# Kernel optimization log

Hardware: AMD Instinct MI355X
Metric: run time of the kernel (lower is better)

Reference implementation:

```python
import jax, jax.numpy as jnp
from jax import lax

D_MODEL = 1024
BATCH = 16
SEQ = 2048
DEPTH = 4
DEC_BATCH = 32
DEC_SEQ = 32
PAST_LEN = 4096

CHUNK = 64
Q_BLOCK = 128
GMLP_CHUNK = 128
D_A = D_MODEL // 4
N_A_HEADS = 4
A_HEAD = D_A // N_A_HEADS
D_B = D_MODEL // 2
N_B_HEADS = 8
V_DIM = D_B // N_B_HEADS
NOPE_DIM = 64
ROPE_DIM = 32
Q_LORA = 384
KV_LORA = 256
ROPE_THETA = 10000.0
ATTN_SCALE = (NOPE_DIM + ROPE_DIM) ** -0.5
D_C = D_MODEL // 4
N_C_BLOCKS = 4
C_HEAD = D_C // N_C_BLOCKS
LRU_CONV = 4
LRU_C = 8.0
D_MIX = D_A + D_B + D_C
IN_SPLITS = (D_A, D_A, Q_LORA, KV_LORA, ROPE_DIM, D_C, D_C)
D_IN = sum(IN_SPLITS)
D_FF = 2816
FFN_CONV = 3
ALPHA = (2.0 * DEPTH) ** 0.25
BETA = (8.0 * DEPTH) ** -0.25
LN_EPS = 1e-5
RMS_EPS = 1e-6


def _split_points(sizes):
    pts, acc = [], 0
    for s in sizes[:-1]:
        acc += s
        pts.append(acc)
    return pts


def layer_norm(x, g, b):
    xf = x.astype(jnp.float32)
    mu = jnp.mean(xf, axis=-1, keepdims=True)
    var = jnp.mean(jnp.square(xf - mu), axis=-1, keepdims=True)
    return ((xf - mu) * lax.rsqrt(var + LN_EPS) * g + b).astype(x.dtype)


def rms_norm(x, g):
    xf = x.astype(jnp.float32)
    ms = jnp.mean(jnp.square(xf), axis=-1, keepdims=True)
    return (xf * lax.rsqrt(ms + RMS_EPS) * g).astype(x.dtype)


def apply_rope(x, pos):
    r = x.shape[-1]
    inv = 1.0 / (ROPE_THETA ** (jnp.arange(0, r, 2, dtype=jnp.float32) / r))
    ang = pos.astype(jnp.float32)[:, None] * inv[None, :]
    cos = jnp.cos(ang)[None, :, None, :]
    sin = jnp.sin(ang)[None, :, None, :]
    xf = x.astype(jnp.float32)
    x1, x2 = xf[..., : r // 2], xf[..., r // 2:]
    return jnp.concatenate([x1 * cos - x2 * sin, x1 * sin + x2 * cos], axis=-1).astype(x.dtype)


def causal_dwconv(x, prev, w, b):
    k = w.shape[0]
    t = x.shape[1]
    xp = jnp.concatenate([prev.astype(x.dtype), x], axis=1)
    y = b + xp[:, 0:t] * w[0]
    for j in range(1, k):
        y = y + xp[:, j:j + t] * w[j]
    return y, xp[:, t:]


def gmlp_spatial_gate(u, v, w_s, b_s):
    bsz, t, _ = v.shape
    ln = min(t, GMLP_CHUNK)
    n = t // ln
    w = jnp.tril(w_s[:, :ln, :ln])
    vb = v.reshape(bsz, n, ln, N_A_HEADS, A_HEAD)
    s = jnp.einsum('hij,bnjhd->bnihd', w, vb) + b_s[:, :ln].T[None, None, :, :, None]
    return u * s.reshape(bsz, t, D_A)


def mla_prompt_attention(q_nope, q_rope, k_nope, k_rope, v):
    bsz, t, h, _ = q_nope.shape
    nb = t // Q_BLOCK
    kchunk = jnp.arange(t) // CHUNK
    neg = jnp.finfo(jnp.float32).min

    def block(args):
        qn, qr, qc = args
        s = (jnp.einsum('bqhd,bkhd->bhqk', qn, k_nope)
             + jnp.einsum('bqhr,bkr->bhqk', qr, k_rope)).astype(jnp.float32) * ATTN_SCALE
        s = jnp.where(kchunk[None, :] <= qc[:, None], s, neg)
        p = jax.nn.softmax(s, axis=-1).astype(v.dtype)
        return jnp.einsum('bhqk,bkhd->bqhd', p, v)

    qn_b = q_nope.reshape(bsz, nb, Q_BLOCK, h, NOPE_DIM).swapaxes(0, 1)
    qr_b = q_rope.reshape(bsz, nb, Q_BLOCK, h, ROPE_DIM).swapaxes(0, 1)
    qc_b = (jnp.arange(t) // CHUNK).reshape(nb, Q_BLOCK)
    out = lax.map(block, (qn_b, qr_b, qc_b))
    return out.swapaxes(0, 1).reshape(bsz, t, h, V_DIM)


def mla_sample_attention(q_nope, q_rope, c_all, kr_all, w_uk, w_uv):
    q_lat = jnp.einsum('bqhd,chd->bqhc', q_nope, w_uk)
    s = (jnp.einsum('bqhc,bkc->bhqk', q_lat, c_all)
         + jnp.einsum('bqhr,bkr->bhqk', q_rope, kr_all)).astype(jnp.float32) * ATTN_SCALE
    p = jax.nn.softmax(s, axis=-1).astype(c_all.dtype)
    o_lat = jnp.einsum('bhqk,bkc->bqhc', p, c_all)
    return jnp.einsum('bqhc,chd->bqhd', o_lat, w_uv)


def linear_recurrence(a, b, h0):
    def combine(left, right):
        a1, b1 = left
        a2, b2 = right
        return a1 * a2, a2 * b1 + b2
    a_cum, b_cum = lax.associative_scan(combine, (a, b), axis=1)
    h = a_cum * h0[:, None, :] + b_cum
    return h, h[:, -1]


def trunk_layer(x, pos, lp, lat_cache, kr_cache, lru_conv_prev, lru_h0, ffn_conv_prev):
    bsz, t, _ = x.shape
    z = x @ lp['w_in']
    u, v, cq, ckv, kr, xc_in, gate_c = jnp.split(z, _split_points(IN_SPLITS), axis=-1)

    u = jax.nn.gelu(u)
    v = jax.nn.gelu(v)
    a_out = gmlp_spatial_gate(u, v, lp['gmlp_w_s'], lp['gmlp_b_s'])

    cq_n = rms_norm(cq, lp['mla_q_norm_g'])
    q = (cq_n @ lp['mla_w_uq']).reshape(bsz, t, N_B_HEADS, NOPE_DIM + ROPE_DIM)
    q_nope = q[..., :NOPE_DIM]
    q_rope = apply_rope(q[..., NOPE_DIM:], pos)
    ckv_n = rms_norm(ckv, lp['mla_kv_norm_g'])
    kr_rot = apply_rope(kr[:, :, None, :], pos)[:, :, 0, :]
    if lat_cache is None:
        k_nope = jnp.einsum('btc,chd->bthd', ckv_n, lp['mla_w_uk'])
        v_b = jnp.einsum('btc,chd->bthd', ckv_n, lp['mla_w_uv'])
        b_out = mla_prompt_attention(q_nope, q_rope, k_nope, kr_rot, v_b)
    else:
        c_all = jnp.concatenate([lat_cache.astype(ckv_n.dtype), ckv_n], axis=1)
        kr_all = jnp.concatenate([kr_cache.astype(kr_rot.dtype), kr_rot], axis=1)
        b_out = mla_sample_attention(q_nope, q_rope, c_all, kr_all, lp['mla_w_uk'], lp['mla_w_uv'])

    xc, lru_conv_new = causal_dwconv(xc_in, lru_conv_prev, lp['lru_conv_w'], lp['lru_conv_b'])
    xb = xc.reshape(bsz, t, N_C_BLOCKS, C_HEAD)
    r = jax.nn.sigmoid(jnp.einsum('btnd,nde->btne', xb, lp['lru_w_r']).reshape(bsz, t, D_C) + lp['lru_b_r'])
    ig = jax.nn.sigmoid(jnp.einsum('btnd,nde->btne', xb, lp['lru_w_i']).reshape(bsz, t, D_C) + lp['lru_b_i'])
    log_a = -LRU_C * r.astype(jnp.float32) * jax.nn.softplus(-lp['lru_lam'].astype(jnp.float32))
    a = jnp.exp(log_a)
    b_in = jnp.sqrt(-jnp.expm1(2.0 * log_a)) * (ig * xc).astype(jnp.float32)
    h, h_last = linear_recurrence(a, b_in, lru_h0.astype(jnp.float32))
    c_out = h.astype(x.dtype) * jax.nn.gelu(gate_c)

    mix = jnp.concatenate([a_out, b_out.reshape(bsz, t, D_B), c_out], axis=-1) @ lp['w_o']
    x = layer_norm(ALPHA * x + mix, lp['ln1_g'], lp['ln1_b'])

    up = x @ lp['ffn_w_up']
    upc, ffn_conv_new = causal_dwconv(up, ffn_conv_prev, lp['ffn_conv_w'], lp['ffn_conv_b'])
    g_ff, val = upc[..., :D_FF], upc[..., D_FF:]
    f = (jax.nn.gelu(g_ff) * val) @ lp['ffn_w_down']
    x = layer_norm(ALPHA * x + f, lp['ln2_g'], lp['ln2_b'])
    return x, v, ckv_n, kr_rot, lru_conv_new, h_last.astype(x.dtype), ffn_conv_new


def setup_inputs(seed: int = 0) -> dict:
    key = jax.random.key(seed)
    ks = iter(jax.random.split(key, 40))
    f32 = jnp.float32

    def nrm(shape, scale):
        return jax.random.normal(next(ks), shape, f32) * scale

    u = jax.random.uniform(next(ks), (DEPTH, D_C), f32, minval=0.9, maxval=0.999)
    a_base = u ** (1.0 / LRU_C)
    lam = jnp.log(a_base) - jnp.log1p(-a_base)
    return {
        'x_prompt': nrm((BATCH, SEQ, D_MODEL), 1.0),
        'x_sample': nrm((DEC_BATCH, DEC_SEQ, D_MODEL), 1.0),
        'cache_kv_latent': nrm((DEPTH, DEC_BATCH, PAST_LEN, KV_LORA), 1.0),
        'cache_k_rope': nrm((DEPTH, DEC_BATCH, PAST_LEN, ROPE_DIM), 1.0),
        'state_lru_h': nrm((DEPTH, DEC_BATCH, D_C), 0.5),
        'state_lru_conv': nrm((DEPTH, DEC_BATCH, LRU_CONV - 1, D_C), 1.0),
        'state_ffn_conv': nrm((DEPTH, DEC_BATCH, FFN_CONV - 1, 2 * D_FF), 1.0),
        'ln1_g': 1.0 + nrm((DEPTH, D_MODEL), 0.02),
        'ln1_b': nrm((DEPTH, D_MODEL), 0.02),
        'ln2_g': 1.0 + nrm((DEPTH, D_MODEL), 0.02),
        'ln2_b': nrm((DEPTH, D_MODEL), 0.02),
        'w_in': nrm((DEPTH, D_MODEL, D_IN), D_MODEL ** -0.5),
        'w_o': nrm((DEPTH, D_MIX, D_MODEL), BETA * D_MIX ** -0.5),
        'gmlp_w_s': nrm((DEPTH, N_A_HEADS, GMLP_CHUNK, GMLP_CHUNK), GMLP_CHUNK ** -0.5),
        'gmlp_b_s': 1.0 + nrm((DEPTH, N_A_HEADS, GMLP_CHUNK), 0.02),
        'mla_q_norm_g': 1.0 + nrm((DEPTH, Q_LORA), 0.02),
        'mla_w_uq': nrm((DEPTH, Q_LORA, N_B_HEADS * (NOPE_DIM + ROPE_DIM)), Q_LORA ** -0.5),
        'mla_kv_norm_g': 1.0 + nrm((DEPTH, KV_LORA), 0.02),
        'mla_w_uk': nrm((DEPTH, KV_LORA, N_B_HEADS, NOPE_DIM), KV_LORA ** -0.5),
        'mla_w_uv': nrm((DEPTH, KV_LORA, N_B_HEADS, V_DIM), KV_LORA ** -0.5),
        'lru_conv_w': nrm((DEPTH, LRU_CONV, D_C), LRU_CONV ** -0.5),
        'lru_conv_b': nrm((DEPTH, D_C), 0.01),
        'lru_w_r': nrm((DEPTH, N_C_BLOCKS, C_HEAD, C_HEAD), C_HEAD ** -0.5),
        'lru_b_r': nrm((DEPTH, D_C), 0.01),
        'lru_w_i': nrm((DEPTH, N_C_BLOCKS, C_HEAD, C_HEAD), C_HEAD ** -0.5),
        'lru_b_i': nrm((DEPTH, D_C), 0.01),
        'lru_lam': lam,
        'ffn_w_up': nrm((DEPTH, D_MODEL, 2 * D_FF), D_MODEL ** -0.5),
        'ffn_conv_w': nrm((DEPTH, FFN_CONV, 2 * D_FF), FFN_CONV ** -0.5),
        'ffn_conv_b': nrm((DEPTH, 2 * D_FF), 0.01),
        'ffn_w_down': nrm((DEPTH, D_FF, D_MODEL), BETA * D_FF ** -0.5),
    }


def reference(x_prompt, x_sample, cache_kv_latent, cache_k_rope, state_lru_h, state_lru_conv,
              state_ffn_conv, ln1_g, ln1_b, ln2_g, ln2_b, w_in, w_o, gmlp_w_s, gmlp_b_s,
              mla_q_norm_g, mla_w_uq, mla_kv_norm_g, mla_w_uk, mla_w_uv, lru_conv_w, lru_conv_b,
              lru_w_r, lru_b_r, lru_w_i, lru_b_i, lru_lam, ffn_w_up, ffn_conv_w, ffn_conv_b,
              ffn_w_down):
    bp, s_len, _ = x_prompt.shape
    t_len = x_sample.shape[1]
    past = cache_kv_latent.shape[2]
    pos_p = jnp.arange(s_len)
    pos_d = past + jnp.arange(t_len)
    zeros_lru_conv = jnp.zeros((bp, LRU_CONV - 1, D_C), x_prompt.dtype)
    zeros_lru_h = jnp.zeros((bp, D_C), x_prompt.dtype)
    zeros_ffn_conv = jnp.zeros((bp, FFN_CONV - 1, 2 * D_FF), x_prompt.dtype)

    xp, xd = x_prompt, x_sample
    p_lat, p_kr, p_h, p_lconv, p_fconv = [], [], [], [], []
    s_lat, s_kr, s_v, s_h, s_lconv, s_fconv = [], [], [], [], [], []
    for l in range(DEPTH):
# ... rest of the reference not shown
```

## Files before the change

kernel.hip:

```cpp
#include <hip/hip_runtime.h>
#include <hip/hip_cooperative_groups.h>
#include <cstdio>
#include <cstdint>
namespace cg = cooperative_groups;

typedef _Float16 h16;
typedef _Float16 h8 __attribute__((ext_vector_type(8)));
typedef _Float16 h4 __attribute__((ext_vector_type(4)));
typedef _Float16 h2 __attribute__((ext_vector_type(2)));
typedef float f4 __attribute__((ext_vector_type(4)));
typedef short s4v __attribute__((__vector_size__(8)));
#define LAS __attribute__((address_space(3)))
#define DEVI __device__ __forceinline__

constexpr int DM = 1024, NB = 16, SEQ = 2048, DEPTH = 4, DBATCH = 32, DSEQ = 32, PAST = 4096;
constexpr int MP = NB * SEQ, MS = DBATCH * DSEQ, MT = MP + MS;
constexpr int DIN = 1696, ZW = 1792, DFF = 2816, DFF2 = 5632;
constexpr int QW = 768, KW = 768, VW = 512, QLW = 2304, CSW = 2560, KNW = 288;
constexpr float ALPHA = 1.681792830507429f;
constexpr float QSCALE = 0.14724444f;
constexpr int NPOS = SEQ + DSEQ;

constexpr size_t O_Y = 0;
constexpr size_t O_PLAT = (size_t)MT * DM;
// ... 270 lines not shown
#pragma unroll
                for (int e = 0; e < 4; ++e) { const float rg = sigmoid_f(acc[r >> 2][0][r & 3][n][e] + vbr[n][e]), ig = sigmoid_f(acc[r >> 2][1][r & 3][n][e] + vbi[n][e]);
                    const float la = rg * vsp[n][e]; oa[e] = __builtin_amdgcn_exp2f(1.4426950408889634f * la); ob[e] = __builtin_amdgcn_sqrtf(one_minus_exp(2.f * la)) * (ig * (float)xv[n][r][e]); }
                *(f4*)(a + (size_t)row * 256 + ch) = oa; *(f4*)(b + (size_t)row * 256 + ch) = ob; } }
    }
};
struct EpiQlat {
    static constexpr bool PERM = true;
    h16* qlat;
    DEVI void operator()(const Acc& acc, const Unit& u, int wr, int wc, int fr, int fq) const {
#pragma unroll
        EPI_ROWS { const int row = u.pm * BM + ai * HALF + wr * 64 + m * 16 + fr;
#pragma unroll
            for (int bj = 0; bj < 2; ++bj) { const int c = bj * HALF + wc * 32 + fq * 8;
                *(h8*)(qlat + (size_t)row * QLW + u.pn * 288 + c) = pack8(acc[ai][bj][m][0] * QSCALE, acc[ai][bj][m][1] * QSCALE); } }
    }
};
struct EpiRes {
    static constexpr bool PERM = true;
    h16* xh; const float* pst; const float* g; const float* b; bool ln; float* ost;
    DEVI void operator()(const Acc& acc, const Unit& u, int wr, int wc, int fr, int fq) const {
        const int rowb = u.pm * BM + wr * 64 + fr, colb = u.pn * BM + wc * 32 + fq * 8, lane = fq * 16 + fr;
        f4 gv[4], bv[4]; float mean[8], rstd[8];
#pragma unroll
        for (int k = 0; k < 4; ++k) { const int col = colb + (k >> 1) * HALF + (k & 1) * 4; gv[k] = ln ? *(const f4*)(g + col) : (f4){1.f, 1.f, 1.f, 1.f}; bv[k] = ln ? *(const f4*)(b + col) : (f4){0.f, 0.f, 0.f, 0.f}; }
#pragma unroll
        for (int r = 0; r < 8; ++r) { mean[r] = 0.f; rstd[r] = 1.f;
            if (ln) { const int row = ROW_OF(r); const float sm = pst[2 * row], sq = pst[2 * row + 1]; mean[r] = sm * (1.f / DM); rstd[r] = rsqrtf(sq * (1.f / DM) - mean[r] * mean[r] + 1e-5f); } }
        h8 cur[2], nxt[2];
#pragma unroll
        for (int bj = 0; bj < 2; ++bj) cur[bj] = *(const h8*)(xh + (size_t)ROW_OF(0) * DM + colb + bj * HALF);
#pragma unroll
        for (int r = 0; r < 8; ++r) { const int row = ROW_OF(r);
            if (r < 7) {
#pragma unroll
                for (int bj = 0; bj < 2; ++bj) nxt[bj] = *(const h8*)(xh + (size_t)ROW_OF(r + 1) * DM + colb + bj * HALF); }
            float s1 = 0.f, s2 = 0.f;
#pragma unroll
            for (int bj = 0; bj < 2; ++bj) { f4 y[2];
#pragma unroll
                for (int n = 0; n < 2; ++n) { const int k = bj * 2 + n;
                    const f4 xv = (f4){(float)cur[bj][4 * n], (float)cur[bj][4 * n + 1], (float)cur[bj][4 * n + 2], (float)cur[bj][4 * n + 3]};
                    y[n] = ((xv - mean[r]) * rstd[r] * gv[k] + bv[k]) * ALPHA + acc[r >> 2][bj][r & 3][n];
                    s1 += (y[n][0] + y[n][1]) + (y[n][2] + y[n][3]); s2 += (y[n][0] * y[n][0] + y[n][1] * y[n][1]) + (y[n][2] * y[n][2] + y[n][3] * y[n][3]); }
                *(h8*)(xh + (size_t)row * DM + colb + bj * HALF) = pack8(y[0], y[1]); }
            s1 += shx(s1, 16, lane); s2 += shx(s2, 16, lane); s1 += shx(s1, 32, lane); s2 += shx(s2, 32, lane);
            if (fq == 0) { atomicAdd(ost + 2 * row, s1); atomicAdd(ost + 2 * row + 1, s2); }
#pragma unroll
            for (int bj = 0; bj < 2; ++bj) cur[bj] = nxt[bj]; }
    }
};
struct EpiUp {
    static constexpr bool PERM = true;
    h16* up; float* pfc; size_t sdelta; const float* st; const float* cv; const float* dv;
    DEVI void operator()(const Acc& acc, const Unit& u, int wr, int wc, int fr, int fq) const {
        const int rowb = u.pm * BM + wr * 64 + fr, colb = u.pn * BM + wc * 32 + fq * 8;
        float mean[8], rstd[8]; f4 c[2][2], d[2][2];
#pragma unroll
        for (int r = 0; r < 8; ++r) { const int row = ROW_OF(r); const float sm = st[2 * row], sq = st[2 * row + 1]; mean[r] = sm * (1.f / DM); rstd[r] = rsqrtf(sq * (1.f / DM) - mean[r] * mean[r] + 1e-5f); }
#pragma unroll
        for (int bj = 0; bj < 2; ++bj)
#pragma unroll
            for (int n = 0; n < 2; ++n) { c[bj][n] = *(const f4*)(cv + colb + bj * HALF + 4 * n); d[bj][n] = *(const f4*)(dv + colb + bj * HALF + 4 * n); }
#pragma unroll
        for (int r = 0; r < 8; ++r) { const int row = ROW_OF(r);
            bool has_st; size_t so;
            if (row < MP) { const int t = row & (SEQ - 1); has_st = t >= SEQ - 2; so = ((size_t)(row >> 11) * 2 + (t - (SEQ - 2))) * DFF2; }
            else { const int rs = row - MP, t = rs & 31; has_st = t >= DSEQ - 2; so = sdelta + ((size_t)(rs >> 5) * 2 + (t - (DSEQ - 2))) * DFF2; }
#pragma unroll
            for (int bj = 0; bj < 2; ++bj) { const int col = colb + bj * HALF;
                const f4 v0 = (acc[r >> 2][bj][r & 3][0] - c[bj][0] * mean[r]) * rstd[r] + d[bj][0], v1 = (acc[r >> 2][bj][r & 3][1] - c[bj][1] * mean[r]) * rstd[r] + d[bj][1];
                *(h8*)(up + (size_t)row * DFF2 + col) = pack8(v0, v1);
                if (has_st) { float* sp = pfc + so + col; *(f4*)sp = v0; *(f4*)(sp + 4) = v1; } } }
    }
};

template <int MODE>
DEVI void transpose_item(const float* W, int ldw, int nblk, h16* WT, int ldd, LAS float* scr, int item, int lane, const float* gs = nullptr, const float* bs = nullptr, float* csum = nullptr, float* dsum = nullptr) {
    const int kb = item / nblk, nb = item % nblk, k0 = 64 * kb, n0 = 32 * nb;
    int nsrc = n0 + (lane & 31);
    if (MODE == 1) { const int n = nsrc; if (n < 512) nsrc = (n >> 6) * 96 + (n & 63); else if (n < 640) nsrc = ((n - 512) >> 4) * 96 + 64 + ((n - 512) & 15); else nsrc = ((n - 640) >> 4) * 96 + 80 + ((n - 640) & 15); }
    float cs = 0.f, ds = 0.f;
#pragma unroll 8
    for (int i = 0; i < 32; ++i) { const int kk = 2 * i + (lane >> 5); float w = W[(size_t)(k0 + kk) * ldw + nsrc]; if (gs) { ds += bs[k0 + kk] * w; w *= gs[k0 + kk]; cs += w; } scr[kk * 33 + (lane & 31)] = w; }
    if (gs && csum) { atomicAdd(csum + nsrc, cs); atomicAdd(dsum + nsrc, ds); }
    __builtin_amdgcn_fence(__ATOMIC_RELEASE, "wavefront"); asm volatile("s_waitcnt lgkmcnt(0)" ::: "memory");
    const int c = lane & 7;
#pragma unroll
    for (int j = 0; j < 4; ++j) { const int n = (lane >> 3) + 8 * j; const LAS float* s = scr + (8 * c) * 33 + n;
        h8 o; o[0] = (h16)s[0 * 33]; o[1] = (h16)s[1 * 33]; o[2] = (h16)s[2 * 33]; o[3] = (h16)s[3 * 33]; o[4] = (h16)s[4 * 33]; o[5] = (h16)s[5 * 33]; o[6] = (h16)s[6 * 33]; o[7] = (h16)s[7 * 33];
        *(h8*)(WT + (size_t)(n0 + n) * ldd + k0 + 8 * c) = o; }
    asm volatile("s_waitcnt lgkmcnt(0)" ::: "memory");
}

template <int NKS, int NCT, int NQS, int KSTR>
DEVI void attn_qk(LAS unsigned char* kbase, const h8 (&qf)[NQS][NKS], f4 (&o)[NQS][NCT], float (&mrow)[NQS], float (&lrow)[NQS], h8 (&pf)[NQS][2], const int nkt, const int lane) {
    const int fr = lane & 15, g = lane >> 4;
    f4 s[NQS][4];
#pragma unroll
    for (int qs = 0; qs < NQS; ++qs)
#pragma unroll
        for (int kt = 0; kt < 4; ++kt) s[qs][kt] = (f4){-1e30f, -1e30f, -1e30f, -1e30f};
#pragma unroll
    for (int kt = 0; kt < 4; ++kt) if (kt < nkt) {
#pragma unroll
        for (int qs = 0; qs < NQS; ++qs) s[qs][kt] = (f4){0.f, 0.f, 0.f, 0.f};
#pragma unroll
        for (int ks = 0; ks < NKS; ++ks) { const h8 kf = *(const LAS h8*)(kbase + (kt * 16 + fr) * KSTR + ks * 64 + g * 16);
#pragma unroll
// ... 241 lines not shown
                    *(h4*)(xc + (size_t)row * 256 + c) = pack4(accv); }
            }
        }
        GSYNC();

        for (int rep = 0; rep < NREP(3); ++rep) if (PHM & (1u << 3)) { PH_BEGIN
          Gemm g{WSP(h16, W_CQN), WSP(h16, W_WUQ + lq * SZ_WUQ), MT, 768, 384, 384, 384}; StaticOrder S; S.init(MT, 768, G, bid);
          EpiQ E{WSP(h16, W_Q), WSP(h16, W_QLAT), WSP(float, W_ROPE), WSP(float, W_ROPE) + NPOS * 16}; gemm_phase(lds, g, S, E, tid); }
        for (int rep = 0; rep < NREP(4); ++rep) if (PHM & (1u << 4)) { PH_BEGIN
          Gemm g{WSP(h16, W_CKVN), WSP(h16, W_WKV + lq * SZ_WKV), MP, 1024, 256, 256, 256}; StaticOrder S; S.init(MP, 1024, G, (bid + G - (396 % G)) % G); EpiKV E{WSP(h16, W_K), WSP(h16, W_V)}; gemm_phase(lds, g, S, E, tid); }
        for (int rep = 0; rep < NREP(5); ++rep) if (PHM & (1u << 5)) { PH_BEGIN
          Gemm g{WSP(h16, W_XC), WSP(h16, W_WG + lq * SZ_WG), MT, 512, 256, 256, 256}; StaticOrder S; S.init(MT, 512, G, (bid + G - (908 % G)) % G);
          EpiGate E{WSP(h16, W_XC), WSP(float, W_A), WSP(float, W_B), kp->in[23] + lq * 256, kp->in[25] + lq * 256, WSP(float, W_SP) + lq * 256}; gemm_phase(lds, g, S, E, tid); }
        for (int rep = 0; rep < NREP(6); ++rep) if (PHM & (1u << 6)) { PH_BEGIN
          Gemm g{WSP(h16, W_CQN) + (size_t)MP * 384, WSP(h16, W_WQL + lq * SZ_WQL), MS, 2048, 384, 384, 384}; StaticOrder S; S.init(MS, 2048, G, (bid + G - (1172 % G)) % G); EpiQlat E{WSP(h16, W_QLAT)}; gemm_phase(lds, g, S, E, tid); }
        for (int rep = 0; rep < NREP(7); ++rep) if (PHM & (1u << 7)) { PH_BEGIN
            const float* gw_s = kp->in[13] + (size_t)lq * 4 * 128 * 128; const float* gb_s = kp->in[14] + (size_t)lq * 4 * 128;
            const h16* z = WSP(h16, W_Z); h16* cat = WSP(h16, W_CAT); h16* cats = WSP(h16, W_CATS);
            const int fr = lane & 15, g4 = lane >> 4, q_ = fr >> 2, p_ = fr & 3;
            for (int item = (bid + G - (1204 % G)) % G; item < 1024 + 128; item += G) {
                const bool samp = item >= 1024; const int head = item & 3; const int ci = samp ? (item - 1024) >> 2 : item >> 2;
                const int R0 = samp ? MP + ci * 32 : ci * 128, L = samp ? 32 : 128;
                __syncthreads();
                for (int id = tid; id < L * 8; id += 512) { const int j = id >> 3, part = id & 7; *(LAS h8*)(lds + j * 144 + part * 16) = *(const h8*)(z + (size_t)(R0 + j) * ZW + 256 + head * 64 + part * 8); }
                __syncthreads();
                const int i0 = 16 * wave;
                if (i0 < L) {
                    f4 sacc[4];
#pragma unroll
                    for (int ct = 0; ct < 4; ++ct) sacc[ct] = (f4){0.f, 0.f, 0.f, 0.f};
                    const int i = i0 + fr;
#pragma unroll
                    for (int ks = 0; ks < 4; ++ks) if (32 * ks <= i0 + 15 && 32 * ks < L) {
                        const int j0 = 32 * ks + 8 * g4; const float* wp = gw_s + ((size_t)head * 128 + i) * 128 + j0; const f4 w0 = *(const f4*)wp, w1 = *(const f4*)(wp + 4);
                        h8 wf;
#pragma unroll
                        for (int e = 0; e < 4; ++e) { wf[e] = (h16)((j0 + e <= i) ? w0[e] : 0.f); wf[4 + e] = (h16)((j0 + 4 + e <= i) ? w1[e] : 0.f); }
#pragma unroll
                        for (int ct = 0; ct < 4; ++ct) { const h4 lo = trrd(lds + (32 * ks + 8 * g4 + q_) * 144 + (16 * ct + 4 * p_) * 2), hi = trrd(lds + (32 * ks + 8 * g4 + 4 + q_) * 144 + (16 * ct + 4 * p_) * 2);
                            sacc[ct] = __builtin_amdgcn_mfma_f32_16x16x32_f16(wf, cat44(lo, hi), sacc[ct], 0, 0, 0); } }
#pragma unroll
                    for (int jx = 0; jx < 4; ++jx) { const int ii = i0 + 4 * g4 + jx; const float bs = gb_s[head * 128 + ii]; const size_t r = (size_t)R0 + ii;
#pragma unroll
                        for (int ct = 0; ct < 4; ++ct) { const int d = head * 64 + 16 * ct + fr; const float uval = (float)z[r * ZW + d]; const h16 o = (h16)(uval * (sacc[ct][jx] + bs));
                            cat[r * 1024 + d] = o; } }
                }
            }
            __syncthreads();
        }
        GSYNC();

        for (int rep = 0; rep < NREP(8); ++rep) if (PHM & (1u << 8)) { PH_BEGIN
            unsigned* counter = WSP(unsigned, W_CTR) + lq * 16 + rep * 8;
            const int fr = lane & 15, g4 = lane >> 4;
            constexpr int N_SA = 256, N_PA = 1024, N_PS = 128, N_SS = 16, N_ALL = N_SA + N_PA + N_PS + N_SS;
            for (;;) {
                __syncthreads();
                if (tid == 0) s_item = (int)atomicAdd(counter, 1u);
                __syncthreads();
                const int qi = s_item;
                if (qi >= N_ALL) break;
                int tix = tid; asm volatile("" : "+v"(tix));
                const int item = qi < N_PS + N_SS ? qi + N_SA + N_PA : qi - (N_PS + N_SS);
                if (item < N_SA) {
                    constexpr int KS = 592;
                    const float* clat = kp->in[2] + (size_t)lq * DBATCH * PAST * 256; const float* ckr = kp->in[3] + (size_t)lq * DBATCH * PAST * 32;
                    const h16* qlat = WSP(h16, W_QLAT); const h16* knew = WSP(h16, W_KNEW); h16* cats = WSP(h16, W_CATS);
                    const int b = item >> 3, hg = (item >> 2) & 1, sp = item & 3, head = 4 * hg + (wave >> 1), tq = 16 * (wave & 1) + fr, t0 = sp * 16;
                    h8 qf[1][9];
#pragma unroll
                    for (int ks = 0; ks < 9; ++ks) qf[0][ks] = *(const h8*)(qlat + (size_t)(b * 32 + tq) * QLW + head * 288 + 32 * ks + 8 * g4);
                    f4 o[1][16]; float mrow[1] = {-1e30f}, lrow[1] = {0.f};
#pragma unroll
                    for (int ct = 0; ct < 16; ++ct) o[0][ct] = (f4){0.f, 0.f, 0.f, 0.f};
                    const float* lb = clat + (size_t)b * PAST * 256 + (size_t)(t0 * 64 + (tix >> 6)) * 256 + (tix & 63) * 4; const float* rb = ckr + (size_t)b * PAST * 32 + (size_t)(t0 * 64 + (tix >> 3)) * 32 + (tix & 7) * 4;
                    const int wl = (tix >> 6) * KS + (tix & 63) * 8, wr_ = (tix >> 3) * KS + 512 + (tix & 7) * 8;
                    f4 pl[4]; f4 pr;
#pragma unroll
                    for (int hf = 0; hf < 2; ++hf) {
#pragma unroll
                        for (int i = 0; i < 4; ++i) pl[i] = *(const f4*)(lb + (size_t)(hf * 4 + i) * 8 * 256);
#pragma unroll
                        for (int i = 0; i < 4; ++i) *(LAS h4*)(lds + wl + (hf * 4 + i) * 8 * KS) = pack4(pl[i]); }
                    pr = *(const f4*)rb;
                    *(LAS h4*)(lds + wr_) = pack4(pr);
                    __syncthreads();
                    for (int t = 0; t < 16; ++t) {
                        LAS unsigned char* cur = lds + (t & 1) * (64 * KS); LAS unsigned char* nxt = lds + ((t + 1) & 1) * (64 * KS);
                        const bool more = t + 1 < 16;
                        if (more) {
#pragma unroll
                            for (int i = 0; i < 4; ++i) pl[i] = *(const f4*)(lb + ((size_t)(t + 1) * 64 + i * 8) * 256);
                            pr = *(const f4*)(rb + (size_t)(t + 1) * 64 * 32);
                        }
                        h8 pf[1][2];
                        attn_qk<9, 16, 1, KS>(cur, qf, o, mrow, lrow, pf, 4, lane);
                        if (more) {
#pragma unroll
                            for (int i = 0; i < 4; ++i) *(LAS h4*)(nxt + wl + i * 8 * KS) = pack4(pl[i]);
                            *(LAS h4*)(nxt + wr_) = pack4(pr);
#pragma unroll
                            for (int i = 0; i < 4; ++i) pl[i] = *(const f4*)(lb + ((size_t)(t + 1) * 64 + (4 + i) * 8) * 256);
                        }
                        attn_pv<16, 1, KS>(cur, o, pf, 4, lane);
                        if (more) {
#pragma unroll
                            for (int i = 0; i < 4; ++i) *(LAS h4*)(nxt + wl + (4 + i) * 8 * KS) = pack4(pl[i]);
                        } else if (sp == 3) {
                            for (int id = tix; id < 32 * 36; id += 512) { const int key = id / 36, part = id % 36; *(LAS h8*)(nxt + key * KS + part * 16) = *(const h8*)(knew + (size_t)(b * 32 + key) * KNW + part * 8); }
                        }
                        __syncthreads();
                    }
                    if (sp == 3) attn_tile<9, 16, 1, KS, KS>(lds, lds, qf, o, mrow, lrow, 2, lane);
                    { unsigned char* pw = ws + W_PART + ((size_t)item * 8 + wave) * SZ_PARTW;
#pragma unroll
                      for (int ct = 0; ct < 16; ++ct) *(f4*)(pw + ct * 1024 + lane * 16) = o[0][ct];
                      *(float*)(pw + 16384 + lane * 4) = mrow[0]; *(float*)(pw + 16640 + lane * 4) = lrow[0]; }
                    asm volatile("s_waitcnt vmcnt(0)" ::: "memory");
                    __syncthreads();
                    if (tix == 0) { __builtin_amdgcn_fence(__ATOMIC_RELEASE, "agent"); asm volatile("s_waitcnt vmcnt(0)" ::: "memory");
                        const unsigned old = xb_add(WSP(unsigned, W_CTR) + 256 + lq * 64 + rep * 512 + (item >> 2), 1u);
                        if (old == 3u) { __builtin_amdgcn_fence(__ATOMIC_ACQUIRE, "agent"); asm volatile("s_waitcnt vmcnt(0)" ::: "memory"); }
                        *((LAS int*)&s_ctl + 3) = (int)old; }
                    __syncthreads();
                    if (*((LAS int*)&s_ctl + 3) == 3) {
                        const unsigned char* p0 = ws + W_PART + ((size_t)(item & ~3) * 8 + wave) * SZ_PARTW;
                        float mi[4], M = -1e30f;
#pragma unroll
                        for (int i = 0; i < 4; ++i) { mi[i] = *(const float*)(p0 + (size_t)i * 8 * SZ_PARTW + 16384 + lane * 4); M = fmaxf(M, mi[i]); }
                        float L = 0.f;
#pragma unroll
                        for (int i = 0; i < 4; ++i) { mi[i] = __builtin_amdgcn_exp2f(mi[i] - M); L += mi[i] * *(const float*)(p0 + (size_t)i * 8 * SZ_PARTW + 16640 + lane * 4); }
                        L += shx(L, 16, lane); L += shx(L, 32, lane); const float inv = 1.f / L;
                        h8 bf[8];
#pragma unroll
                        for (int ks = 0; ks < 8; ++ks) { f4 u0 = (f4){0.f, 0.f, 0.f, 0.f}, u1 = u0;
#pragma unroll
                            for (int i = 0; i < 4; ++i) { u0 += *(const f4*)(p0 + (size_t)i * 8 * SZ_PARTW + (2 * ks) * 1024 + lane * 16) * mi[i]; u1 += *(const f4*)(p0 + (size_t)i * 8 * SZ_PARTW + (2 * ks + 1) * 1024 + lane * 16) * mi[i]; }
                            bf[ks] = pack8(u0 * inv, u1 * inv); }
                        const h16* wuvt = WSP(h16, W_WOS + lq * SZ_WOS) + (size_t)head * 64 * 256;
                        h16* dst = cats + (size_t)(b * 32 + tq) * 1024 + 256 + head * 64 + 4 * g4;
#pragma unroll
                        for (int dt = 0; dt < 4; ++dt) { f4 od = (f4){0.f, 0.f, 0.f, 0.f};
#pragma unroll
                            for (int ks = 0; ks < 8; ++ks) { const h16* wp = wuvt + (size_t)(16 * dt + fr) * 256 + 32 * ks + 4 * g4;
                                od = __builtin_amdgcn_mfma_f32_16x16x32_f16(cat44(*(const h4*)wp, *(const h4*)(wp + 16)), bf[ks], od, 0, 0, 0); }
                            *(h4*)(dst + 16 * dt) = pack4(od); }
                    }
                } else if (item < N_SA + N_PA) {
                    constexpr int KS = 208, VS = 144, KBUF = 64 * KS, VBUF = 64 * VS;
                    const h16* qb = WSP(h16, W_Q); const h16* kb = WSP(h16, W_K); const h16* vb = WSP(h16, W_V); h16* cat = WSP(h16, W_CAT);
                    const int it = item - N_SA, qblk = 7 - (it >> 7), bh = it & 127, b = bh >> 3, head = bh & 7;
                    const int r0 = qblk * 256 + 32 * wave, ntw = (r0 >> 6) + 1, ntb = 4 * (qblk + 1);
                    h8 qf[2][3];
#pragma unroll
                    for (int qs = 0; qs < 2; ++qs)
#pragma unroll
                        for (int ks = 0; ks < 3; ++ks) qf[qs][ks] = *(const h8*)(qb + (size_t)(b * SEQ + r0 + 16 * qs + fr) * QW + head * 96 + 32 * ks + 8 * g4);
                    f4 o[2][4]; float mrow[2] = {-1e30f, -1e30f}, lrow[2] = {0.f, 0.f};
#pragma unroll
                    for (int qs = 0; qs < 2; ++qs)
#pragma unroll
                        for (int ct = 0; ct < 4; ++ct) o[qs][ct] = (f4){0.f, 0.f, 0.f, 0.f};
                    const int k0key = tix / 12, k0part = tix % 12, k1key = (tix + 512) / 12, k1part = (tix + 512) % 12, vkey = tix >> 3, vpart = tix & 7;
                    const h16* kg0 = kb + (size_t)b * SEQ * KW + head * 96 + (size_t)k0key * KW + k0part * 8; const h16* kg1 = kb + (size_t)b * SEQ * KW + head * 96 + (size_t)k1key * KW + k1part * 8;
                    const h16* vg = vb + (size_t)b * SEQ * VW + head * 64 + (size_t)vkey * VW + vpart * 8;
                    const int lk0 = k0key * KS + k0part * 16, lk1 = k1key * KS + k1part * 16, lv = 2 * KBUF + vkey * VS + vpart * 16;
                    h8 pk0, pk1 = (h8){0, 0, 0, 0, 0, 0, 0, 0}, pv;
                    pk0 = *(const h8*)kg0; if (tix < 256) pk1 = *(const h8*)kg1; pv = *(const h8*)vg;
                    *(LAS h8*)(lds + lk0) = pk0; if (tix < 256) *(LAS h8*)(lds + lk1) = pk1; *(LAS h8*)(lds + lv) = pv;
                    __syncthreads();
                    for (int t = 0; t < ntb; ++t) {
                        const int co = (t & 1), no = ((t + 1) & 1);
                        if (t + 1 < ntb) { const size_t ro = (size_t)(t + 1) * 64;
                            pk0 = *(const h8*)(kg0 + ro * KW); if (tix < 256) pk1 = *(const h8*)(kg1 + ro * KW); pv = *(const h8*)(vg + ro * VW); }
                        if (t < ntw) attn_tile<3, 4, 2, KS, VS>(lds + co * KBUF, lds + 2 * KBUF + co * VBUF, qf, o, mrow, lrow, 4, lane);
                        if (t + 1 < ntb) { *(LAS h8*)(lds + no * KBUF + lk0) = pk0; if (tix < 256) *(LAS h8*)(lds + no * KBUF + lk1) = pk1; *(LAS h8*)(lds + no * VBUF + lv) = pv; }
                        __syncthreads();
                    }
#pragma unroll
                    for (int qs = 0; qs < 2; ++qs) { float lt = lrow[qs]; lt += shx(lt, 16, lane); lt += shx(lt, 32, lane); const float inv = 1.f / lt;
                        h16* dst = cat + (size_t)(b * SEQ + r0 + 16 * qs + fr) * 1024 + 256 + head * 64 + 4 * g4;
#pragma unroll
                        for (int ct = 0; ct < 4; ++ct) *(h4*)(dst + 16 * ct) = pack4(o[qs][ct] * inv); }
                } else if (item < N_SA + N_PA + N_PS) {
                    const float* abuf = WSP(float, W_A); const float* bbuf = WSP(float, W_B); const h16* z = WSP(h16, W_Z); h16* cat = WSP(h16, W_CAT);
                    const int it = item - N_SA - N_PA, b = it >> 3, ch = (it & 7) * 32 + (lane & 31), seg = wave * 2 + (lane >> 5), tl = seg * 32 + (lane & 31);
                    const size_t rbase = (size_t)b * SEQ + seg * 128;
                    float A = 1.f, B = 0.f;
#pragma unroll 16
                    for (int i = 0; i < 128; ++i) { const float a = abuf[(rbase + i) * 256 + ch], bb = bbuf[(rbase + i) * 256 + ch]; B = a * B + bb; A *= a; }
                    LAS float* sA = (LAS float*)lds; LAS float* sB = sA + 512;
                    sA[tl] = A; sB[tl] = B;
                    __syncthreads();
                    float h = 0.f;
                    for (int s2 = 0; s2 < seg; ++s2) h = sA[s2 * 32 + (lane & 31)] * h + sB[s2 * 32 + (lane & 31)];
#pragma unroll 16
                    for (int i = 0; i < 128; ++i) { const float a = abuf[(rbase + i) * 256 + ch], bb = bbuf[(rbase + i) * 256 + ch]; h = a * h + bb;
                        const float gt = (float)z[(rbase + i) * ZW + 1440 + ch]; cat[(rbase + i) * 1024 + 768 + ch] = (h16)(h * gt); }
                    if (seg == 15) out[O_PH + ((size_t)lq * NB + b) * 256 + ch] = h;
                } else {
                    const float* abuf = WSP(float, W_A); const float* bbuf = WSP(float, W_B); const h16* z = WSP(h16, W_Z); h16* cats = WSP(h16, W_CATS);
                    const int it = item - N_SA - N_PA - N_PS, idx = it * 512 + tix, b = idx >> 8, ch = idx & 255;
                    float h = kp->in[4][((size_t)lq * DBATCH + b) * 256 + ch];
                    for (int t = 0; t < DSEQ; ++t) { const size_t r = (size_t)MP + b * 32 + t; h = abuf[r * 256 + ch] * h + bbuf[r * 256 + ch];
                        const float gt = (float)z[r * ZW + 1440 + ch]; cats[(size_t)(b * 32 + t) * 1024 + 768 + ch] = (h16)(h * gt); }
                    out[O_SH + ((size_t)lq * DBATCH + b) * 256 + ch] = h;
                }
            }
        }
        GSYNC();

        for (int rep = 0; rep < NREP(9); ++rep) if (PHM & (1u << 9)) { PH_BEGIN
          const int lp = lq > 0 ? lq - 1 : 0;
          Gemm g{WSP(h16, W_CAT), WSP(h16, W_WO + lq * SZ_WO), MT, 1024, 1024, 1024, 1024}; StaticOrder S; S.init(MT, 1024, G, bid);
          EpiRes E{WSP(h16, W_XH), WSP(float, W_STATS + (size_t)(lp * 2 + 1) * SZ_STATS), kp->in[9] + lp * DM, kp->in[10] + lp * DM, lq > 0, WSP(float, W_STATS + (size_t)(lq * 2) * SZ_STATS)}; gemm_phase(lds, g, S, E, tid); }
        GSYNC();

        for (int rep = 0; rep < NREP(12); ++rep) if (PHM & (1u << 12)) { PH_BEGIN
          Gemm g{WSP(h16, W_XH), WSP(h16, W_WUP + lq * SZ_WUP), MT, DFF2, 1024, 1024, 1024}; StaticOrder S; S.init(MT, DFF2, G, bid);
          EpiUp E{WSP(h16, W_UP), out + O_PFC + (size_t)lq * NB * 2 * DFF2, (O_SFC + (size_t)lq * DBATCH * 2 * DFF2) - (O_PFC + (size_t)lq * NB * 2 * DFF2), WSP(float, W_STATS + (size_t)(lq * 2) * SZ_STATS), WSP(float, W_CD + lq * SZ_CD) + 2 * ZW, WSP(float, W_CD + lq * SZ_CD) + 2 * ZW + DFF2}; gemm_phase(lds, g, S, E, tid); }
        GSYNC();

        for (int rep = 0; rep < NREP(13); ++rep) if (PHM & (1u << 13)) { PH_BEGIN
            conv_gate_items((unsigned)((MP / 4) * (DFF / 8)) + (unsigned)gtid, (unsigned)((MT / 4) * (DFF / 8)), (unsigned)NGT, 4, WSP(h16, W_UP), WSP(h16, W_ACT),
                            kp->in[28] + (size_t)lq * 3 * DFF2, kp->in[29] + (size_t)lq * DFF2, kp->in[6] + (size_t)lq * DBATCH * 2 * DFF2); }
        GSYNC();
        for (int rep = 0; rep < NREP(13); ++rep) if (PHM & (1u << 13)) { PH_BEGIN
            if (bid < 16) { const size_t ro = (size_t)(MP / BM + (bid >> 2)) * BM;
                Gemm g{WSP(h16, W_ACT) + ro * DFF, WSP(h16, W_WDN + lq * SZ_WDN), BM, 1024, DFF, DFF, DFF}; StaticOrder S; S.init(BM, 1024, 4, bid & 3);
                EpiRes E{WSP(h16, W_XH) + ro * DM, WSP(float, W_STATS + (size_t)(lq * 2) * SZ_STATS) + 2 * ro, kp->in[7] + lq * DM, kp->in[8] + lq * DM, true, WSP(float, W_STATS + (size_t)(lq * 2 + 1) * SZ_STATS) + 2 * ro}; gemm_phase(lds, g, S, E, tid); }
            else conv_gate_items((unsigned)(gtid - 16 * 512), (unsigned)((DFF / 8) * (MP / 32)), (unsigned)(NGT - 16 * 512), 32, WSP(h16, W_UP), WSP(h16, W_ACT),
                                 kp->in[28] + (size_t)lq * 3 * DFF2, kp->in[29] + (size_t)lq * DFF2, kp->in[6] + (size_t)lq * DBATCH * 2 * DFF2); }
        GSYNC();

        for (int rep = 0; rep < NREP(14); ++rep) if (PHM & (1u << 14)) { PH_BEGIN
          Gemm g{WSP(h16, W_ACT), WSP(h16, W_WDN + lq * SZ_WDN), MP, 1024, DFF, DFF, DFF}; StaticOrder S; S.init(MP, 1024, G, bid); EpiRes E{WSP(h16, W_XH), WSP(float, W_STATS + (size_t)(lq * 2) * SZ_STATS), kp->in[7] + lq * DM, kp->in[8] + lq * DM, true, WSP(float, W_STATS + (size_t)(lq * 2 + 1) * SZ_STATS)}; gemm_phase(lds, g, S, E, tid); }
        GSYNC();

    }
    { const int l = DEPTH - 1; PH_BEGIN
        const float* gg = kp->in[9] + lq * DM; const float* bb = kp->in[10] + lq * DM; const h16* pre2 = WSP(h16, W_XH); const float* st = WSP(float, W_STATS + (size_t)(lq * 2 + 1) * SZ_STATS);
        for (size_t i = gtid; i < (size_t)MT * (DM / 4); i += NGT) { const int row = (int)(i >> 8), c = (int)(i & 255) * 4;
            const float sm = st[2 * row], sq = st[2 * row + 1], mean = sm * (1.f / DM), rstd = rsqrtf(sq * (1.f / DM) - mean * mean + 1e-5f);
            const h4 xv = *(const h4*)(pre2 + (size_t)row * DM + c);
            *(f4*)(out + O_Y + (size_t)row * DM + c) = ((f4){(float)xv[0], (float)xv[1], (float)xv[2], (float)xv[3]} - mean) * rstd * *(const f4*)(gg + c) + *(const f4*)(bb + c); }
    }
}

extern "C" void kernel_launch(void* const* d_in, const int* in_sizes, int n_in, void* d_out, int out_size, void* d_ws, size_t ws_size, hipStream_t stream) {
    constexpr size_t kDynLds = STAGE_BYTES;
    static int grid_blocks = 0;
    if (!grid_blocks) {
        if (n_in != 31 || (size_t)out_size != O_END || ws_size < W_END) { fprintf(stderr, "kernel_launch: unexpected shapes n_in %d out %d ws %zu (need %zu)\n", n_in, out_size, ws_size, (size_t)W_END); grid_blocks = -1; return; }
        int dev = 0, cus = 0, per_cu = 0;
        hipGetDevice(&dev);
        hipDeviceGetAttribute(&cus, hipDeviceAttributeMultiprocessorCount, dev);
        hipFuncSetAttribute((const void*)trunk_fwd, hipFuncAttributeMaxDynamicSharedMemorySize, (int)kDynLds);
        hipOccupancyMaxActiveBlocksPerMultiprocessor(&per_cu, (const void*)trunk_fwd, 512, kDynLds);
        if (per_cu < 1) per_cu = 1;
        grid_blocks = cus * per_cu;
        if (grid_blocks > 256) grid_blocks = 256;
        if (grid_blocks < 32) { fprintf(stderr, "kernel_launch: grid %d too small\n", grid_blocks); grid_blocks = -1; return; }
    }
    if (grid_blocks < 0) return;
    hipMemsetAsync((char*)d_ws + W_CTR, 0, W_ZERO_END, stream);
    Params p{};
    for (int i = 0; i < 31; ++i) p.in[i] = (const float*)d_in[i];
    p.out = (float*)d_out; p.ws = (unsigned char*)d_ws;
    void* args[] = {&p};
    hipError_t e = hipLaunchCooperativeKernel((const void*)trunk_fwd, dim3(grid_blocks), dim3(512), args, kDynLds, stream);
    if (e != hipSuccess) fprintf(stderr, "cooperative launch failed: %s (grid %d)\n", hipGetErrorString(e), grid_blocks);
}
```

Baseline: 6.596 ms.

## Run sample-row output and up projections inside attention work queue via counters

The sample-group (decode) rows' output projection and FFN up-projection tiles are moved into the dynamic work queue of the attention phase. They are gated by release/acquire counters that track completion of the sample attention, LRU and projection items. The sample-row conv-gate step is moved into the output-projection phase, which removes one grid-wide barrier, and the big GEMMs now cover only the prompt rows. This is meant to hide the small, low-occupancy decode GEMMs behind the long attention phase. In exchange it adds spin-waits that can stall blocks, plus dependence on how the queue is ordered.

```diff
diff --git a/kernel.hip b/kernel.hip
--- a/kernel.hip
+++ b/kernel.hip
@@ -346,9 +346,9 @@
 };
 struct EpiUp {
     static constexpr bool PERM = true;
-    h16* up; float* pfc; size_t sdelta; const float* st; const float* cv; const float* dv;
+    h16* up; float* pfc; size_t sdelta; const float* st; const float* cv; const float* dv; int rowoff;
     DEVI void operator()(const Acc& acc, const Unit& u, int wr, int wc, int fr, int fq) const {
-        const int rowb = u.pm * BM + wr * 64 + fr, colb = u.pn * BM + wc * 32 + fq * 8;
+        const int rowb = rowoff + u.pm * BM + wr * 64 + fr, colb = u.pn * BM + wc * 32 + fq * 8;
         float mean[8], rstd[8]; f4 c[2][2], d[2][2];
 #pragma unroll
         for (int r = 0; r < 8; ++r) { const int row = ROW_OF(r); const float sm = st[2 * row], sq = st[2 * row + 1]; mean[r] = sm * (1.f / DM); rstd[r] = rsqrtf(sq * (1.f / DM) - mean[r] * mean[r] + 1e-5f); }
@@ -696,8 +696,9 @@
 
         for (int rep = 0; rep < NREP(8); ++rep) if (PHM & (1u << 8)) { PH_BEGIN
             unsigned* counter = WSP(unsigned, W_CTR) + lq * 16 + rep * 8;
-            const int fr = lane & 15, g4 = lane >> 4;
-            constexpr int N_SA = 256, N_PA = 1024, N_PS = 128, N_SS = 16, N_ALL = N_SA + N_PA + N_PS + N_SS;
+            constexpr int N_SA = 256, N_PA = 1024, N_PS = 128, N_SS = 16, N_WO = 16, N_UP = 88, N_ALL = N_SA + N_PA + N_PS + N_SS + N_WO + N_UP, Q_WO = N_PS + N_SS + N_SA + 256, Q_UP = Q_WO + N_WO + 256;
+            unsigned* wdone = WSP(unsigned, W_CTR) + 800 + lq * 8 + rep * 4;
+            unsigned* sdone = WSP(unsigned, W_CTR) + 768 + lq * 2 + rep;
             for (;;) {
                 __syncthreads();
                 if (tid == 0) s_item = (int)atomicAdd(counter, 1u);
@@ -705,8 +706,29 @@
                 const int qi = s_item;
                 if (qi >= N_ALL) break;
                 int tix = tid; asm volatile("" : "+v"(tix));
-                const int item = qi < N_PS + N_SS ? qi + N_SA + N_PA : qi - (N_PS + N_SS);
-                if (item < N_SA) {
+                const int ln = tix & 63, fr = ln & 15, g4 = ln >> 4;
+                const int qj = qi < Q_WO ? qi : (qi < Q_WO + N_WO ? -1 : (qi < Q_UP ? qi - N_WO : (qi < Q_UP + N_UP ? -2 : qi - N_WO - N_UP)));
+                const int item = qj < 0 ? qj : (qj < N_PS + N_SS ? qj + N_SA + N_PA : qj - (N_PS + N_SS));
+                if (item == -2) {
+                    const int ui = qi - Q_UP, pnl = ui / 22, pnc = ui - pnl * 22;
+                    if (tix == 0) { unsigned sp = 0; while (xb_ld(wdone + pnl) < 4u) { __builtin_amdgcn_s_sleep(4); if (++sp > (1u << 22)) break; }
+                        __builtin_amdgcn_fence(__ATOMIC_ACQUIRE, "agent"); asm volatile("s_waitcnt vmcnt(0)" ::: "memory"); }
+                    __syncthreads();
+                    const int ro = (MP / BM + pnl) * BM;
+                    Gemm g{WSP(h16, W_XH) + (size_t)ro * DM, WSP(h16, W_WUP + lq * SZ_WUP), BM, DFF2, 1024, 1024, 1024}; StaticOrder S; S.init(BM, DFF2, 22, pnc);
+                    EpiUp E{WSP(h16, W_UP), out + O_PFC + (size_t)lq * NB * 2 * DFF2, (O_SFC + (size_t)lq * DBATCH * 2 * DFF2) - (O_PFC + (size_t)lq * NB * 2 * DFF2), WSP(float, W_STATS + (size_t)(lq * 2) * SZ_STATS), WSP(float, W_CD + lq * SZ_CD) + 2 * ZW, WSP(float, W_CD + lq * SZ_CD) + 2 * ZW + DFF2, ro};
+                    gemm_phase(lds, g, S, E, tix);
+                } else if (item < 0) {
+                    if (tix == 0) { unsigned sp = 0; while (xb_ld(sdone) < 80u) { __builtin_amdgcn_s_sleep(4); if (++sp > (1u << 22)) break; }
+                        __builtin_amdgcn_fence(__ATOMIC_ACQUIRE, "agent"); asm volatile("s_waitcnt vmcnt(0)" ::: "memory"); }
+                    __syncthreads();
+                    const int wi = qi - Q_WO, lp = lq > 0 ? lq - 1 : 0; const size_t ro = (size_t)(MP / BM + (wi >> 2)) * BM;
+                    Gemm g{WSP(h16, W_CAT) + ro * 1024, WSP(h16, W_WO + lq * SZ_WO), BM, 1024, 1024, 1024, 1024}; StaticOrder S; S.init(BM, 1024, 4, wi & 3);
+                    EpiRes E{WSP(h16, W_XH) + ro * DM, WSP(float, W_STATS + (size_t)(lp * 2 + 1) * SZ_STATS) + 2 * ro, kp->in[9] + lp * DM, kp->in[10] + lp * DM, lq > 0, WSP(float, W_STATS + (size_t)(lq * 2) * SZ_STATS) + 2 * ro};
+                    gemm_phase(lds, g, S, E, tix);
+                    __syncthreads();
+                    if (tix == 0) { __builtin_amdgcn_fence(__ATOMIC_RELEASE, "agent"); asm volatile("s_waitcnt vmcnt(0)" ::: "memory"); (void)xb_add(wdone + (wi >> 2), 1u); }
+                } else if (item < N_SA) {
                     constexpr int KS = 592;
                     const float* clat = kp->in[2] + (size_t)lq * DBATCH * PAST * 256; const float* ckr = kp->in[3] + (size_t)lq * DBATCH * PAST * 32;
                     const h16* qlat = WSP(h16, W_QLAT); const h16* knew = WSP(h16, W_KNEW); h16* cats = WSP(h16, W_CATS);
@@ -738,7 +760,7 @@
                             pr = *(const f4*)(rb + (size_t)(t + 1) * 64 * 32);
                         }
                         h8 pf[1][2];
-                        attn_qk<9, 16, 1, KS>(cur, qf, o, mrow, lrow, pf, 4, lane);
+                        attn_qk<9, 16, 1, KS>(cur, qf, o, mrow, lrow, pf, 4, ln);
                         if (more) {
 #pragma unroll
                             for (int i = 0; i < 4; ++i) *(LAS h4*)(nxt + wl + i * 8 * KS) = pack4(pl[i]);
@@ -746,7 +768,7 @@
 #pragma unroll
                             for (int i = 0; i < 4; ++i) pl[i] = *(const f4*)(lb + ((size_t)(t + 1) * 64 + (4 + i) * 8) * 256);
                         }
-                        attn_pv<16, 1, KS>(cur, o, pf, 4, lane);
+                        attn_pv<16, 1, KS>(cur, o, pf, 4, ln);
                         if (more) {
 #pragma unroll
                             for (int i = 0; i < 4; ++i) *(LAS h4*)(nxt + wl + (4 + i) * 8 * KS) = pack4(pl[i]);
@@ -755,11 +777,11 @@
                         }
                         __syncthreads();
                     }
-                    if (sp == 3) attn_tile<9, 16, 1, KS, KS>(lds, lds, qf, o, mrow, lrow, 2, lane);
+                    if (sp == 3) attn_tile<9, 16, 1, KS, KS>(lds, lds, qf, o, mrow, lrow, 2, ln);
                     { unsigned char* pw = ws + W_PART + ((size_t)item * 8 + wave) * SZ_PARTW;
 #pragma unroll
-                      for (int ct = 0; ct < 16; ++ct) *(f4*)(pw + ct * 1024 + lane * 16) = o[0][ct];
-                      *(float*)(pw + 16384 + lane * 4) = mrow[0]; *(float*)(pw + 16640 + lane * 4) = lrow[0]; }
+                      for (int ct = 0; ct < 16; ++ct) *(f4*)(pw + ct * 1024 + ln * 16) = o[0][ct];
+                      *(float*)(pw + 16384 + ln * 4) = mrow[0]; *(float*)(pw + 16640 + ln * 4) = lrow[0]; }
                     asm volatile("s_waitcnt vmcnt(0)" ::: "memory");
                     __syncthreads();
                     if (tix == 0) { __builtin_amdgcn_fence(__ATOMIC_RELEASE, "agent"); asm volatile("s_waitcnt vmcnt(0)" ::: "memory");
@@ -771,16 +793,16 @@
                         const unsigned char* p0 = ws + W_PART + ((size_t)(item & ~3) * 8 + wave) * SZ_PARTW;
                         float mi[4], M = -1e30f;
 #pragma unroll
-                        for (int i = 0; i < 4; ++i) { mi[i] = *(const float*)(p0 + (size_t)i * 8 * SZ_PARTW + 16384 + lane * 4); M = fmaxf(M, mi[i]); }
+                        for (int i = 0; i < 4; ++i) { mi[i] = *(const float*)(p0 + (size_t)i * 8 * SZ_PARTW + 16384 + ln * 4); M = fmaxf(M, mi[i]); }
                         float L = 0.f;
 #pragma unroll
-                        for (int i = 0; i < 4; ++i) { mi[i] = __builtin_amdgcn_exp2f(mi[i] - M); L += mi[i] * *(const float*)(p0 + (size_t)i * 8 * SZ_PARTW + 16640 + lane * 4); }
-                        L += shx(L, 16, lane); L += shx(L, 32, lane); const float inv = 1.f / L;
+                        for (int i = 0; i < 4; ++i) { mi[i] = __builtin_amdgcn_exp2f(mi[i] - M); L += mi[i] * *(const float*)(p0 + (size_t)i * 8 * SZ_PARTW + 16640 + ln * 4); }
+                        L += shx(L, 16, ln); L += shx(L, 32, ln); const float inv = 1.f / L;
                         h8 bf[8];
 #pragma unroll
                         for (int ks = 0; ks < 8; ++ks) { f4 u0 = (f4){0.f, 0.f, 0.f, 0.f}, u1 = u0;
 #pragma unroll
-                            for (int i = 0; i < 4; ++i) { u0 += *(const f4*)(p0 + (size_t)i * 8 * SZ_PARTW + (2 * ks) * 1024 + lane * 16) * mi[i]; u1 += *(const f4*)(p0 + (size_t)i * 8 * SZ_PARTW + (2 * ks + 1) * 1024 + lane * 16) * mi[i]; }
+                            for (int i = 0; i < 4; ++i) { u0 += *(const f4*)(p0 + (size_t)i * 8 * SZ_PARTW + (2 * ks) * 1024 + ln * 16) * mi[i]; u1 += *(const f4*)(p0 + (size_t)i * 8 * SZ_PARTW + (2 * ks + 1) * 1024 + ln * 16) * mi[i]; }
                             bf[ks] = pack8(u0 * inv, u1 * inv); }
                         const h16* wuvt = WSP(h16, W_WOS + lq * SZ_WOS) + (size_t)head * 64 * 256;
                         h16* dst = cats + (size_t)(b * 32 + tq) * 1024 + 256 + head * 64 + 4 * g4;
@@ -790,6 +812,8 @@
                             for (int ks = 0; ks < 8; ++ks) { const h16* wp = wuvt + (size_t)(16 * dt + fr) * 256 + 32 * ks + 4 * g4;
                                 od = __builtin_amdgcn_mfma_f32_16x16x32_f16(cat44(*(const h4*)wp, *(const h4*)(wp + 16)), bf[ks], od, 0, 0, 0); }
                             *(h4*)(dst + 16 * dt) = pack4(od); }
+                        asm volatile("s_waitcnt vmcnt(0)" ::: "memory"); __syncthreads();
+                        if (tix == 0) { __builtin_amdgcn_fence(__ATOMIC_RELEASE, "agent"); asm volatile("s_waitcnt vmcnt(0)" ::: "memory"); (void)xb_add(sdone, 1u); }
                     }
                 } else if (item < N_SA + N_PA) {
                     constexpr int KS = 208, VS = 144, KBUF = 64 * KS, VBUF = 64 * VS;
@@ -818,18 +842,18 @@
                         const int co = (t & 1), no = ((t + 1) & 1);
                         if (t + 1 < ntb) { const size_t ro = (size_t)(t + 1) * 64;
                             pk0 = *(const h8*)(kg0 + ro * KW); if (tix < 256) pk1 = *(const h8*)(kg1 + ro * KW); pv = *(const h8*)(vg + ro * VW); }
-                        if (t < ntw) attn_tile<3, 4, 2, KS, VS>(lds + co * KBUF, lds + 2 * KBUF + co * VBUF, qf, o, mrow, lrow, 4, lane);
+                        if (t < ntw) attn_tile<3, 4, 2, KS, VS>(lds + co * KBUF, lds + 2 * KBUF + co * VBUF, qf, o, mrow, lrow, 4, ln);
                         if (t + 1 < ntb) { *(LAS h8*)(lds + no * KBUF + lk0) = pk0; if (tix < 256) *(LAS h8*)(lds + no * KBUF + lk1) = pk1; *(LAS h8*)(lds + no * VBUF + lv) = pv; }
                         __syncthreads();
                     }
 #pragma unroll
-                    for (int qs = 0; qs < 2; ++qs) { float lt = lrow[qs]; lt += shx(lt, 16, lane); lt += shx(lt, 32, lane); const float inv = 1.f / lt;
+                    for (int qs = 0; qs < 2; ++qs) { float lt = lrow[qs]; lt += shx(lt, 16, ln); lt += shx(lt, 32, ln); const float inv = 1.f / lt;
                         h16* dst = cat + (size_t)(b * SEQ + r0 + 16 * qs + fr) * 1024 + 256 + head * 64 + 4 * g4;
 #pragma unroll
                         for (int ct = 0; ct < 4; ++ct) *(h4*)(dst + 16 * ct) = pack4(o[qs][ct] * inv); }
                 } else if (item < N_SA + N_PA + N_PS) {
                     const float* abuf = WSP(float, W_A); const float* bbuf = WSP(float, W_B); const h16* z = WSP(h16, W_Z); h16* cat = WSP(h16, W_CAT);
-                    const int it = item - N_SA - N_PA, b = it >> 3, ch = (it & 7) * 32 + (lane & 31), seg = wave * 2 + (lane >> 5), tl = seg * 32 + (lane & 31);
+                    const int it = item - N_SA - N_PA, b = it >> 3, ch = (it & 7) * 32 + (ln & 31), seg = wave * 2 + (ln >> 5), tl = seg * 32 + (ln & 31);
                     const size_t rbase = (size_t)b * SEQ + seg * 128;
                     float A = 1.f, B = 0.f;
 #pragma unroll 16
@@ -838,7 +862,7 @@
                     sA[tl] = A; sB[tl] = B;
                     __syncthreads();
                     float h = 0.f;
-                    for (int s2 = 0; s2 < seg; ++s2) h = sA[s2 * 32 + (lane & 31)] * h + sB[s2 * 32 + (lane & 31)];
+                    for (int s2 = 0; s2 < seg; ++s2) h = sA[s2 * 32 + (ln & 31)] * h + sB[s2 * 32 + (ln & 31)];
 #pragma unroll 16
                     for (int i = 0; i < 128; ++i) { const float a = abuf[(rbase + i) * 256 + ch], bb = bbuf[(rbase + i) * 256 + ch]; h = a * h + bb;
                         const float gt = (float)z[(rbase + i) * ZW + 1440 + ch]; cat[(rbase + i) * 1024 + 768 + ch] = (h16)(h * gt); }
@@ -850,26 +874,26 @@
                     for (int t = 0; t < DSEQ; ++t) { const size_t r = (size_t)MP + b * 32 + t; h = abuf[r * 256 + ch] * h + bbuf[r * 256 + ch];
                         const float gt = (float)z[r * ZW + 1440 + ch]; cats[(size_t)(b * 32 + t) * 1024 + 768 + ch] = (h16)(h * gt); }
                     out[O_SH + ((size_t)lq * DBATCH + b) * 256 + ch] = h;
+                    asm volatile("s_waitcnt vmcnt(0)" ::: "memory"); __syncthreads();
+                    if (tix == 0) { __builtin_amdgcn_fence(__ATOMIC_RELEASE, "agent"); asm volatile("s_waitcnt vmcnt(0)" ::: "memory"); (void)xb_add(sdone, 1u); }
                 }
             }
         }
         GSYNC();
 
         for (int rep = 0; rep < NREP(9); ++rep) if (PHM & (1u << 9)) { PH_BEGIN
+          conv_gate_items((unsigned)((MP / 4) * (DFF / 8)) + (unsigned)gtid, (unsigned)((MT / 4) * (DFF / 8)), (unsigned)NGT, 4, WSP(h16, W_UP), WSP(h16, W_ACT),
+                          kp->in[28] + (size_t)lq * 3 * DFF2, kp->in[29] + (size_t)lq * DFF2, kp->in[6] + (size_t)lq * DBATCH * 2 * DFF2);
           const int lp = lq > 0 ? lq - 1 : 0;
-          Gemm g{WSP(h16, W_CAT), WSP(h16, W_WO + lq * SZ_WO), MT, 1024, 1024, 1024, 1024}; StaticOrder S; S.init(MT, 1024, G, bid);
+          Gemm g{WSP(h16, W_CAT), WSP(h16, W_WO + lq * SZ_WO), MP, 1024, 1024, 1024, 1024}; StaticOrder S; S.init(MP, 1024, G, bid);
           EpiRes E{WSP(h16, W_XH), WSP(float, W_STATS + (size_t)(lp * 2 + 1) * SZ_STATS), kp->in[9] + lp * DM, kp->in[10] + lp * DM, lq > 0, WSP(float, W_STATS + (size_t)(lq * 2) * SZ_STATS)}; gemm_phase(lds, g, S, E, tid); }
         GSYNC();
 
         for (int rep = 0; rep < NREP(12); ++rep) if (PHM & (1u << 12)) { PH_BEGIN
-          Gemm g{WSP(h16, W_XH), WSP(h16, W_WUP + lq * SZ_WUP), MT, DFF2, 1024, 1024, 1024}; StaticOrder S; S.init(MT, DFF2, G, bid);
-          EpiUp E{WSP(h16, W_UP), out + O_PFC + (size_t)lq * NB * 2 * DFF2, (O_SFC + (size_t)lq * DBATCH * 2 * DFF2) - (O_PFC + (size_t)lq * NB * 2 * DFF2), WSP(float, W_STATS + (size_t)(lq * 2) * SZ_STATS), WSP(float, W_CD + lq * SZ_CD) + 2 * ZW, WSP(float, W_CD + lq * SZ_CD) + 2 * ZW + DFF2}; gemm_phase(lds, g, S, E, tid); }
+          Gemm g{WSP(h16, W_XH), WSP(h16, W_WUP + lq * SZ_WUP), MP, DFF2, 1024, 1024, 1024}; StaticOrder S; S.init(MP, DFF2, G, bid);
+          EpiUp E{WSP(h16, W_UP), out + O_PFC + (size_t)lq * NB * 2 * DFF2, (O_SFC + (size_t)lq * DBATCH * 2 * DFF2) - (O_PFC + (size_t)lq * NB * 2 * DFF2), WSP(float, W_STATS + (size_t)(lq * 2) * SZ_STATS), WSP(float, W_CD + lq * SZ_CD) + 2 * ZW, WSP(float, W_CD + lq * SZ_CD) + 2 * ZW + DFF2, 0}; gemm_phase(lds, g, S, E, tid); }
         GSYNC();
 
-        for (int rep = 0; rep < NREP(13); ++rep) if (PHM & (1u << 13)) { PH_BEGIN
-            conv_gate_items((unsigned)((MP / 4) * (DFF / 8)) + (unsigned)gtid, (unsigned)((MT / 4) * (DFF / 8)), (unsigned)NGT, 4, WSP(h16, W_UP), WSP(h16, W_ACT),
-                            kp->in[28] + (size_t)lq * 3 * DFF2, kp->in[29] + (size_t)lq * DFF2, kp->in[6] + (size_t)lq * DBATCH * 2 * DFF2); }
-        GSYNC();
         for (int rep = 0; rep < NREP(13); ++rep) if (PHM & (1u << 13)) { PH_BEGIN
             if (bid < 16) { const size_t ro = (size_t)(MP / BM + (bid >> 2)) * BM;
                 Gemm g{WSP(h16, W_ACT) + ro * DFF, WSP(h16, W_WDN + lq * SZ_WDN), BM, 1024, DFF, DFF, DFF}; StaticOrder S; S.init(BM, 1024, 4, bid & 3);
```

Result: no change. 6.501 ms (-1.4%).
